# Kernel tuning notes

Measured on AMD Instinct MI355X. Metric: run time of the kernel, lower is better.

Reference implementation:

```python
"""One inference step (1 trunk layer) of a hybrid causal decoder with Hymba-style parallel head groups.

Layer: x -> x + W_out[ concat( dilated sliding-window attention (3 dilation groups, denominator-weighted),
                               short gated conv mixer ) ]( RMSNorm(x) )
        -> + squared-ReLU MLP( RMSNorm(.) ) ; final RMSNorm.  No positional encoding (NoPE).

Inputs:
  x_prompt        (BATCH, SEQ, D_MODEL)          positions 0..SEQ-1
  x_sample        (DEC_BATCH, DEC_SEQ, D_MODEL)  positions PAST_LEN..PAST_LEN+DEC_SEQ-1
  cache_kv_w128   (DEPTH, DEC_BATCH, min(128, PAST_LEN), 2, HEADS_PER_GROUP, HEAD_DIM)   last rows of K/V (group w=128,d=1)
  cache_kv_w512   (DEPTH, DEC_BATCH, min(512, PAST_LEN), 2, HEADS_PER_GROUP, HEAD_DIM)   (group w=512,d=4)
  cache_kv_w2048  (DEPTH, DEC_BATCH, min(2048, PAST_LEN), 2, HEADS_PER_GROUP, HEAD_DIM)  (group w=2048,d=16)
  state_conv      (DEPTH, DEC_BATCH, CONV_K-1, CONV_CH)  last (width-1) conv input rows (C * h)
  weights: norm_attn_g (DEPTH,D), w_in (DEPTH,D,IN_WIDTH), conv_w (DEPTH,CONV_K,CONV_CH), w_out (DEPTH,MIX_WIDTH,D),
           norm_mlp_g (DEPTH,D), w_up (DEPTH,D,D_FF), w_down (DEPTH,D_FF,D), norm_final_g (D,)

Output tuple:
  (y_prompt        (BATCH, SEQ, D_MODEL),
   y_sample        (DEC_BATCH, DEC_SEQ, D_MODEL),
   new_kv_w128_p   (DEPTH, BATCH, min(128, SEQ), 2, H, HD),
   new_kv_w512_p   (DEPTH, BATCH, min(512, SEQ), 2, H, HD),
   new_kv_w2048_p  (DEPTH, BATCH, min(2048, SEQ), 2, H, HD),
   new_conv_p      (DEPTH, BATCH, CONV_K-1, CONV_CH),
   new_kv_w128_s   (DEPTH, DEC_BATCH, min(128, PAST_LEN+DEC_SEQ), 2, H, HD),
   new_kv_w512_s   (DEPTH, DEC_BATCH, min(512, PAST_LEN+DEC_SEQ), 2, H, HD),
   new_kv_w2048_s  (DEPTH, DEC_BATCH, min(2048, PAST_LEN+DEC_SEQ), 2, H, HD),
   new_conv_s      (DEPTH, DEC_BATCH, CONV_K-1, CONV_CH))
"""
import jax, jax.numpy as jnp
from jax import lax

D_MODEL = 1024
BATCH = 8
SEQ = 8192
DEPTH = 1
DEC_BATCH = 128
DEC_SEQ = 8
PAST_LEN = 8192

WINDOWS = (128, 512, 2048)
DILATIONS = (1, 4, 16)
N_GROUPS = 3
HEADS_PER_GROUP = 4
HEAD_DIM = D_MODEL // 16
GROUP_WIDTH = HEADS_PER_GROUP * HEAD_DIM
ATTN_WIDTH = N_GROUPS * GROUP_WIDTH
CONV_CH = D_MODEL - ATTN_WIDTH
MIX_WIDTH = ATTN_WIDTH + CONV_CH
CONV_K = 3
IN_WIDTH = 3 * ATTN_WIDTH + 3 * CONV_CH
SPLITS = (ATTN_WIDTH, 2 * ATTN_WIDTH, 3 * ATTN_WIDTH,
          3 * ATTN_WIDTH + CONV_CH, 3 * ATTN_WIDTH + 2 * CONV_CH)
D_FF = 4 * D_MODEL
QBLOCK = 128
EPS = 1e-6


def rmsnorm(x, g):
    xf = x.astype(jnp.float32)
    y = xf * lax.rsqrt(jnp.mean(xf * xf, axis=-1, keepdims=True) + EPS)
    return (y * g.astype(jnp.float32)).astype(x.dtype)


def dilated_group_attn(q, k_ctx, v_ctx, q_idx, dilation, n_keys):
    """q: [B,T,H,HD]; k_ctx,v_ctx: [B,N,H,HD]; q_idx: [T] context index of each query.
    Each query reads context rows at distances 0, d, 2d, ..., n_keys-1 times d (gathered by stride).
    Returns output [B,T,H,HD] and log softmax denominator [B,T,H]."""
    idx = q_idx[:, None] - dilation * jnp.arange(n_keys, dtype=jnp.int32)[None, :]
    valid = idx >= 0
    idx = jnp.maximum(idx, 0)
    k_g = jnp.take(k_ctx, idx, axis=1)
    v_g = jnp.take(v_ctx, idx, axis=1)
    s = jnp.einsum("bthd,btkhd->bhtk", q, k_g).astype(jnp.float32) * (HEAD_DIM ** -0.5)
    s = jnp.where(valid[None, None], s, -jnp.inf)
    lse = jax.nn.logsumexp(s, axis=-1)
    p = jnp.exp(s - lse[..., None])
    o = jnp.einsum("bhtk,btkhd->bthd", p.astype(v_ctx.dtype), v_g)
    return o, jnp.transpose(lse, (0, 2, 1))


def attend_groups(q, k_ctxs, v_ctxs, q_idxs):
    """q: [B,T,G,H,HD]. Runs the three (window, dilation) groups and weights each head slot's
    group outputs by their softmax denominators (softmax over groups of log-denominators)."""
    b, t = q.shape[0], q.shape[1]
    outs, lses = [], []
    for g in range(N_GROUPS):
        o, lse = dilated_group_attn(q[:, :, g], k_ctxs[g], v_ctxs[g], q_idxs[g],
                                    DILATIONS[g], WINDOWS[g] // DILATIONS[g] + 1)
        outs.append(o)
        lses.append(lse)
    o = jnp.stack(outs, axis=2)
    lse = jnp.stack(lses, axis=2)
    alpha = jax.nn.softmax(lse, axis=2)
    return (o * alpha[..., None].astype(o.dtype)).reshape(b, t, ATTN_WIDTH)


def mixing_sublayer(xn, kv_pasts, conv_past, w_in, conv_w, w_out, blocked):
    """Parallel head groups: one combined input projection, attention groups + gated conv, one output projection."""
    b, t, _ = xn.shape
    proj = jnp.einsum("btd,de->bte", xn, w_in)
    q, k, v, gate_b, gate_c, h = jnp.split(proj, SPLITS, axis=-1)
    q = q.reshape(b, t, N_GROUPS, HEADS_PER_GROUP, HEAD_DIM)
    k = k.reshape(b, t, N_GROUPS, HEADS_PER_GROUP, HEAD_DIM)
    v = v.reshape(b, t, N_GROUPS, HEADS_PER_GROUP, HEAD_DIM)

    k_ctxs, v_ctxs, q_idxs, new_kv = [], [], [], []
    for g in range(N_GROUPS):
        kv_new = jnp.stack([k[:, :, g], v[:, :, g]], axis=2)
        if kv_pasts is None:
            ctx = kv_new
            base = 0
        else:
            ctx = jnp.concatenate([kv_pasts[g], kv_new], axis=1)
            base = kv_pasts[g].shape[1]
        n_ctx = ctx.shape[1]
        k_ctxs.append(ctx[:, :, 0])
        v_ctxs.append(ctx[:, :, 1])
        q_idxs.append(base + jnp.arange(t, dtype=jnp.int32))
        new_kv.append(ctx[:, n_ctx - min(WINDOWS[g], n_ctx):])

    if blocked:
        def block_fn(start):
            qb = lax.dynamic_slice_in_dim(q, start, QBLOCK, axis=1)
            idx = start + jnp.arange(QBLOCK, dtype=jnp.int32)
            return attend_groups(qb, k_ctxs, v_ctxs, [idx] * N_GROUPS)
        starts = jnp.arange(t // QBLOCK, dtype=jnp.int32) * QBLOCK
        attn = lax.map(block_fn, starts)
        attn = jnp.transpose(attn, (1, 0, 2, 3)).reshape(b, t, ATTN_WIDTH)
    else:
        attn = attend_groups(q, k_ctxs, v_ctxs, q_idxs)

    u = gate_c * h
    past = jnp.zeros((b, CONV_K - 1, CONV_CH), u.dtype) if conv_past is None else conv_past
    cctx = jnp.concatenate([past, u], axis=1)
    y = conv_w[0] * cctx[:, 0:t]
    for j in range(1, CONV_K):
        y = y + conv_w[j] * cctx[:, j:j + t]
    conv_out = gate_b * y
    new_conv = cctx[:, cctx.shape[1] - (CONV_K - 1):]

    mixed = jnp.concatenate([attn, conv_out], axis=-1)
    return jnp.einsum("bte,ed->btd", mixed, w_out), new_kv, new_conv


def squared_relu_mlp(x, w_up, w_down):
    hdn = jnp.square(jax.nn.relu(jnp.einsum("btd,df->btf", x, w_up)))
    return jnp.einsum("btf,fd->btd", hdn, w_down)


def run_trunk(x, kv_caches, conv_state, norm_attn_g, w_in, conv_w, w_out,
              norm_mlp_g, w_up, w_down, norm_final_g, blocked):
    new_kv = [[], [], []]
    new_conv = []
    for l in range(DEPTH):
        kv_pasts = None if kv_caches is None else [c[l] for c in kv_caches]
        cpast = None if conv_state is None else conv_state[l]
        mix, kv_l, conv_l = mixing_sublayer(rmsnorm(x, norm_attn_g[l]), kv_pasts, cpast,
                                            w_in[l], conv_w[l], w_out[l], blocked)
        x = x + mix
        x = x + squared_relu_mlp(rmsnorm(x, norm_mlp_g[l]), w_up[l], w_down[l])
        for g in range(N_GROUPS):
            new_kv[g].append(kv_l[g])
        new_conv.append(conv_l)
    y = rmsnorm(x, norm_final_g)
    return (y, jnp.stack(new_kv[0]), jnp.stack(new_kv[1]), jnp.stack(new_kv[2]), jnp.stack(new_conv))


def setup_inputs(seed: int = 0) -> dict:
    key = jax.random.key(seed)
    ks = jax.random.split(key, 16)
    f32 = jnp.float32
    lens = [min(w, PAST_LEN) for w in WINDOWS]
    return {
        "x_prompt": jax.random.normal(ks[0], (BATCH, SEQ, D_MODEL), f32),
        "x_sample": jax.random.normal(ks[1], (DEC_BATCH, DEC_SEQ, D_MODEL), f32),
        "cache_kv_w128": jax.random.normal(ks[2], (DEPTH, DEC_BATCH, lens[0], 2, HEADS_PER_GROUP, HEAD_DIM), f32),
        "cache_kv_w512": jax.random.normal(ks[3], (DEPTH, DEC_BATCH, lens[1], 2, HEADS_PER_GROUP, HEAD_DIM), f32),
        "cache_kv_w2048": jax.random.normal(ks[4], (DEPTH, DEC_BATCH, lens[2], 2, HEADS_PER_GROUP, HEAD_DIM), f32),
        "state_conv": 0.5 * jax.random.normal(ks[5], (DEPTH, DEC_BATCH, CONV_K - 1, CONV_CH), f32),
        "norm_attn_g": 1.0 + 0.02 * jax.random.normal(ks[6], (DEPTH, D_MODEL), f32),
        "w_in": jax.random.normal(ks[7], (DEPTH, D_MODEL, IN_WIDTH), f32) * D_MODEL ** -0.5,
        "conv_w": jax.random.normal(ks[8], (DEPTH, CONV_K, CONV_CH), f32) * CONV_K ** -0.5,
        "w_out": jax.random.normal(ks[9], (DEPTH, MIX_WIDTH, D_MODEL), f32) * MIX_WIDTH ** -0.5,
        "norm_mlp_g": 1.0 + 0.02 * jax.random.normal(ks[10], (DEPTH, D_MODEL), f32),
        "w_up": jax.random.normal(ks[11], (DEPTH, D_MODEL, D_FF), f32) * D_MODEL ** -0.5,
        "w_down": jax.random.normal(ks[12], (DEPTH, D_FF, D_MODEL), f32) * D_FF ** -0.5,
        "norm_final_g": 1.0 + 0.02 * jax.random.normal(ks[13], (D_MODEL,), f32),
    }


def reference(x_prompt, x_sample, cache_kv_w128, cache_kv_w512, cache_kv_w2048, state_conv,
              norm_attn_g, w_in, conv_w, w_out, norm_mlp_g, w_up, w_down, norm_final_g):
    y_prompt, kv128_p, kv512_p, kv2048_p, conv_p = run_trunk(
        x_prompt, None, None, norm_attn_g, w_in, conv_w, w_out,
        norm_mlp_g, w_up, w_down, norm_final_g, True)
    y_sample, kv128_s, kv512_s, kv2048_s, conv_s = run_trunk(
        x_sample, [cache_kv_w128, cache_kv_w512, cache_kv_w2048], state_conv,
        norm_attn_g, w_in, conv_w, w_out, norm_mlp_g, w_up, w_down, norm_final_g, False)
    return (y_prompt, y_sample, kv128_p, kv512_p, kv2048_p, conv_p,
            kv128_s, kv512_s, kv2048_s, conv_s)
```

## Files before the change

### kernel.hip

```cpp
#include <hip/hip_runtime.h>
#include <cstdio>
#include <cstdint>
#include <hip/hip_cooperative_groups.h>
namespace cg = cooperative_groups;
namespace pg8 {
#define PG8_LAS __attribute__((address_space(3)))
typedef unsigned short bf16_t;
typedef short bf16x8 __attribute__((ext_vector_type(8)));
typedef float f32x4 __attribute__((ext_vector_type(4)));
typedef unsigned u32x4 __attribute__((ext_vector_type(4)));
constexpr int BM = 256, BK = 64, HALF = 128, HTB = HALF * BK * 2  , STAGE_BYTES = 8 * HTB, NXCD = 8, WGM = 8;

__host__ __device__ __forceinline__ int lds_byte(int r, int c) { const int st = (r >> 4) * 2 + (c >> 5), rr = r & 15, cc = c & 31, ob = rr * 64 + cc * 2; return st * 1024 + (ob ^ (((ob >> 9) & 1) << 5)); }
__host__ __device__ __forceinline__ void stage_rc(int b, int& R, int& C) { const int st = b / 1024, sb = b % 1024, swz = sb ^ (((sb >> 9) & 1) << 5); R = (st >> 1) * 16 + swz / 64; C = (st & 1) * 32 + (swz % 64) / 2; }
__host__ __device__ __forceinline__ int perm32(int rho) { const int n = rho >> 4, i = rho & 15; return 8 * (i >> 2) + 4 * n + (i & 3); }

struct Unit { int pm, pn; };
struct Gemm { const bf16_t* A; const bf16_t* Bt; int M, N, K; };

struct StaticOrder {
    int nM, nN, nwg, G, c;
    __host__ __device__ void init(int M, int N, int G_, int c_) { nM = M / BM; nN = N / BM; nwg = nM * nN; G = G_; c = c_; }
    __host__ __device__ bool next(int i, Unit& u) const {
        const long L = (long)i * G + c; if (L >= nwg) return false;
        int wgid = (int)L; { const int q = nwg / NXCD, r = nwg % NXCD, xcd = wgid % NXCD, off = wgid / NXCD; wgid = (xcd < r ? xcd * (q + 1) : r * (q + 1) + (xcd - r) * q) + off; }
        const int nig = WGM * nN, gid = wgid / nig, fm = gid * WGM, gsz = (nM - fm) < WGM ? (nM - fm) : WGM;
        u.pm = fm + ((wgid % nig) % gsz); u.pn = (wgid % nig) / gsz; return true;
    }
    __device__ __forceinline__ void a_ready(const Unit&) const {}
    __device__ __forceinline__ void done(const Unit&) const {}
};

__device__ __forceinline__ unsigned cvt_pk_bf16(float lo, float hi) { unsigned r; asm volatile("v_cvt_pk_bf16_f32 %0, %1, %2" : "=v"(r) : "v"(lo), "v"(hi)); return r; }
typedef float f32x2 __attribute__((ext_vector_type(2)));
template <int MODE> struct EpiScaleBf16 {
    static constexpr bool PERM = true, AFTER_DRAIN = false;
    bf16_t* O; int ldc; const float* rs; float eps;
    __device__ __forceinline__ void operator()(const f32x4 (&acc)[2][2][4][2], const Unit& u, int wr, int wc, int fr, int fq) const {
        const int row0 = u.pm * BM + wr * 64 + fr; const int col0 = u.pn * BM + wc * 32 + 8 * fq;
#pragma unroll
        for (int ai = 0; ai < 2; ++ai)
#pragma unroll
            for (int m = 0; m < 4; ++m) { const int row = row0 + ai * HALF + m * 16; float sc;
                if (MODE == 0) sc = rs[row];
                else { const f32x4* p = (const f32x4*)(rs + (size_t)row * 16); const f32x4 a = p[0], b = p[1], c = p[2], d = p[3];
                    const float ss = ((a[0] + a[1]) + (a[2] + a[3])) + ((b[0] + b[1]) + (b[2] + b[3])) + ((c[0] + c[1]) + (c[2] + c[3])) + ((d[0] + d[1]) + (d[2] + d[3]));
                    sc = __builtin_amdgcn_rsqf(ss * (1.0f / 1024.0f) + eps); }
                bf16_t* rowp = O + (size_t)row * ldc + col0;
#pragma unroll
                for (int bj = 0; bj < 2; ++bj) { f32x4 v0 = acc[ai][bj][m][0] * sc, v1 = acc[ai][bj][m][1] * sc;
                    if (MODE == 1) {
#pragma unroll
                        for (int e = 0; e < 4; ++e) { const float x0 = fmaxf(v0[e], 0.f), x1 = fmaxf(v1[e], 0.f); v0[e] = x0 * x0; v1[e] = x1 * x1; } }
                    u32x4 w; w.x = cvt_pk_bf16(v0[0], v0[1]); w.y = cvt_pk_bf16(v0[2], v0[3]); w.z = cvt_pk_bf16(v1[0], v1[1]); w.w = cvt_pk_bf16(v1[2], v1[3]);
                    *(u32x4*)(rowp + bj * HALF) = w; } }
    }
};
template <bool WB> struct EpiRes {
    static constexpr bool PERM = false, AFTER_DRAIN = false;
    const float* base0; const float* base1; int split_row; float* out; bf16_t* xb; float* stats;
    __device__ __forceinline__ void operator()(const f32x4 (&acc)[2][2][4][2], const Unit& u, int wr, int wc, int fr, int fq) const {
        typedef unsigned u32x2v __attribute__((ext_vector_type(2)));
        const int col0 = u.pn * BM + wc * 32 + 4 * fq; const int rt0 = u.pm * BM;
        const float* base = rt0 < split_row ? base0 : base1; const int rsub = rt0 < split_row ? 0 : split_row;
#pragma unroll
        for (int ai = 0; ai < 2; ++ai)
#pragma unroll
            for (int m = 0; m < 4; ++m) { const int r = rt0 + ai * HALF + wr * 64 + m * 16 + fr; const size_t off = (size_t)r * 1024 + col0, offb = (size_t)(r - rsub) * 1024 + col0; float ss = 0.f;
#pragma unroll
                for (int bj = 0; bj < 2; ++bj)
#pragma unroll
                    for (int n = 0; n < 2; ++n) { const f32x4 bs = *(const f32x4*)(base + offb + bj * HALF + n * 16); const f32x4 o = bs + acc[ai][bj][m][n];
                        *(f32x4*)(out + off + bj * HALF + n * 16) = o;
                        if (WB) { u32x2v w; w.x = cvt_pk_bf16(o[0], o[1]); w.y = cvt_pk_bf16(o[2], o[3]); *(u32x2v*)(xb + off + bj * HALF + n * 16) = w; }
                        ss += (o[0] * o[0] + o[1] * o[1]) + (o[2] * o[2] + o[3] * o[3]); }
                ss += __shfl_xor(ss, 16); ss += __shfl_xor(ss, 32);
                if (fq == 0) stats[(size_t)r * 16 + u.pn * 4 + wc] = ss;
                if (m & 1) asm volatile("" ::: "memory"); }
    }
};

template <class Epi, class Sched, bool ALIGN_EPI = false, bool SP2 = false>
__device__ __forceinline__ void gemm_phase(PG8_LAS unsigned char* lds, const Gemm g, const Sched& S, const Epi& E) {
    const int tid = threadIdx.x, wid = __builtin_amdgcn_readfirstlane(tid >> 6), lane = tid & 63, wr = wid >> 2, wc = wid & 3, fr = lane & 15, fq = lane >> 4;
    const int K = g.K, nt = K / BK;
    unsigned voffA[2], voffB[2];
#pragma unroll
    for (int i = 0; i < 2; ++i) { int R, C; stage_rc(tid * 16 + i * 8192, R, C); const int Rb = Epi::PERM ? ((R & ~31) + perm32(R & 31)) : R;
        voffA[i] = (unsigned)(R * K + C) * 2u; voffB[i] = (unsigned)(Rb * K + C) * 2u; }
    const size_t kstep = (size_t)(BK * 2);
    const size_t hstep = (size_t)HALF * K * 2;
    const size_t tstep = 2 * hstep;
    const unsigned ldsw = (unsigned)wid * 1024u;
    const int aoff = lds_byte(wr * 64 + fr, fq * 8), boff = lds_byte(wc * 32 + fr, fq * 8);
#define PG8_SA(b, h) (((b) * 2 + (h)) * HTB)
#define PG8_SB(b, h) ((4 + (b) * 2 + (h)) * HTB)
#define PG8_STAGE(bufoff, gbase, voff) do { _Pragma("unroll") for (int _i = 0; _i < 2; ++_i) \
        __builtin_amdgcn_global_load_lds((const unsigned*)((const char*)(gbase) + (voff)[_i]), (PG8_LAS unsigned*)(lds + (bufoff) + ldsw + _i * 8192), 16, 0, 0); } while (0)
#define PG8_LDA(dst, b, h) do { _Pragma("unroll") for (int m = 0; m < 4; ++m) _Pragma("unroll") for (int k = 0; k < 2; ++k) dst[m][k] = *(const PG8_LAS bf16x8*)(lds + PG8_SA(b, h) + aoff + m * 2048 + k * 1024); } while (0)
#define PG8_LDB(dst, b, h) do { _Pragma("unroll") for (int n = 0; n < 2; ++n) _Pragma("unroll") for (int k = 0; k < 2; ++k) dst[n][k] = *(const PG8_LAS bf16x8*)(lds + PG8_SB(b, h) + boff + n * 2048 + k * 1024); } while (0)
#define PG8_MMA(ai, bj, At, Bt) do { __builtin_amdgcn_s_setprio(1); _Pragma("unroll") for (int m = 0; m < 4; ++m) _Pragma("unroll") for (int n = 0; n < 2; ++n) _Pragma("unroll") for (int k = 0; k < 2; ++k) \
        acc[ai][bj][m][n] = __builtin_amdgcn_mfma_f32_16x16x32_bf16(Bt[n][k], At[m][k], acc[ai][bj][m][n], 0, 0, 0); __builtin_amdgcn_s_setprio(0); } while (0)
#define PG8_WAIT_V(n) asm volatile("s_waitcnt vmcnt(" #n ")" ::: "memory")
#define PG8_WAIT_L(n) asm volatile("s_waitcnt lgkmcnt(" #n ")" ::: "memory")
#define PG8_BAR __builtin_amdgcn_s_barrier()
#define PG8_SCHED __builtin_amdgcn_sched_barrier(0)
    Unit cur, nxt; int ui = 0;
    if (!S.next(0, cur)) return;
    f32x4 acc[2][2][4][2];
#pragma unroll
    for (int a = 0; a < 2; ++a)
#pragma unroll
        for (int b = 0; b < 2; ++b)
#pragma unroll
            for (int m = 0; m < 4; ++m)
#pragma unroll
                for (int n = 0; n < 2; ++n) acc[a][b][m][n] = (f32x4){0.f, 0.f, 0.f, 0.f};
    bf16x8 At[4][2], B0[2][2], B1[2][2];
    const char* cA = (const char*)g.A + (size_t)cur.pm * tstep; const char* cB = (const char*)g.Bt + (size_t)cur.pn * tstep;
    S.a_ready(cur);
    if constexpr (SP2) {
        PG8_STAGE(PG8_SB(0, 0), cB, voffB); PG8_STAGE(PG8_SB(0, 1), cB + hstep, voffB); PG8_STAGE(PG8_SA(0, 0), cA, voffA); PG8_STAGE(PG8_SA(0, 1), cA + hstep, voffA);
        if (wr == 1) PG8_BAR;
        PG8_WAIT_V(2); PG8_BAR;
        PG8_STAGE(PG8_SB(1, 0), cB + kstep, voffB); PG8_STAGE(PG8_SA(1, 0), cA + kstep, voffA); PG8_STAGE(PG8_SB(1, 1), cB + hstep + kstep, voffB);
        PG8_WAIT_V(6); PG8_BAR;
    } else {
        PG8_STAGE(PG8_SB(0, 0), cB, voffB); PG8_STAGE(PG8_SA(0, 0), cA, voffA); PG8_STAGE(PG8_SB(0, 1), cB + hstep, voffB); PG8_STAGE(PG8_SA(0, 1), cA + hstep, voffA);
        if (wr == 1) PG8_BAR;
        PG8_WAIT_V(4); PG8_BAR;
        PG8_STAGE(PG8_SB(1, 0), cB + kstep, voffB); PG8_STAGE(PG8_SA(1, 0), cA + kstep, voffA); PG8_STAGE(PG8_SB(1, 1), cB + hstep + kstep, voffB);
        PG8_WAIT_V(6); PG8_BAR;
    }
    for (;;) {
        const bool has_next = S.next(ui + 1, nxt);
        const char* nA = has_next ? (const char*)g.A + (size_t)nxt.pm * tstep : cA; const char* nB = has_next ? (const char*)g.Bt + (size_t)nxt.pn * tstep : cB;
        for (int t = 0; t < nt; t += 2) {
            const bool last = (t == nt - 2);
            const char* a1 = cA + (size_t)(t + 1) * kstep;
            const char* a2 = last ? nA : cA + (size_t)(t + 2) * kstep; const char* b2 = last ? nB : cB + (size_t)(t + 2) * kstep;
            const char* a3 = a2 + kstep; const char* b3 = b2 + kstep;
            if (last && has_next) S.a_ready(nxt);
            if constexpr (SP2) {
            PG8_LDB(B0, 0, 0); PG8_LDB(B1, 0, 1); PG8_SCHED; PG8_LDA(At, 0, 0); PG8_STAGE(PG8_SA(1, 1), a1 + hstep, voffA);
            PG8_WAIT_V(8); PG8_WAIT_L(0); PG8_BAR; PG8_MMA(0, 0, At, B0); PG8_MMA(0, 1, At, B1); PG8_BAR; PG8_SCHED;
            PG8_LDA(At, 0, 1); PG8_STAGE(PG8_SB(0, 0), b2, voffB); PG8_STAGE(PG8_SB(0, 1), b2 + hstep, voffB); PG8_STAGE(PG8_SA(0, 0), a2, voffA);
            PG8_WAIT_V(8); PG8_WAIT_L(0); PG8_BAR; PG8_MMA(1, 0, At, B0); PG8_MMA(1, 1, At, B1); PG8_BAR; PG8_SCHED;
            PG8_LDB(B0, 1, 0); PG8_LDB(B1, 1, 1); PG8_SCHED; PG8_LDA(At, 1, 0); PG8_STAGE(PG8_SA(0, 1), a2 + hstep, voffA);
            PG8_WAIT_V(8); PG8_WAIT_L(0); PG8_BAR; PG8_MMA(0, 0, At, B0); PG8_MMA(0, 1, At, B1); PG8_BAR; PG8_SCHED;
            PG8_LDA(At, 1, 1); PG8_STAGE(PG8_SB(1, 0), b3, voffB); PG8_STAGE(PG8_SB(1, 1), b3 + hstep, voffB); PG8_STAGE(PG8_SA(1, 0), a3, voffA);
            PG8_WAIT_V(8); PG8_WAIT_L(0); PG8_BAR; PG8_MMA(1, 0, At, B0); PG8_MMA(1, 1, At, B1); PG8_BAR; PG8_SCHED;
            } else {
            PG8_LDB(B0, 0, 0); PG8_SCHED; PG8_LDA(At, 0, 0); PG8_STAGE(PG8_SA(1, 1), a1 + hstep, voffA);
            PG8_WAIT_L(8); PG8_BAR; PG8_WAIT_L(0); PG8_MMA(0, 0, At, B0); PG8_BAR; PG8_SCHED;
            PG8_LDB(B1, 0, 1); PG8_STAGE(PG8_SB(0, 0), b2, voffB);
            PG8_BAR; PG8_WAIT_L(0); PG8_MMA(0, 1, At, B1); PG8_BAR;
            PG8_LDA(At, 0, 1); PG8_STAGE(PG8_SA(0, 0), a2, voffA);
            PG8_BAR; PG8_WAIT_L(0); PG8_MMA(1, 0, At, B0); PG8_BAR; PG8_SCHED;
            PG8_STAGE(PG8_SB(0, 1), b2 + hstep, voffB);
            PG8_WAIT_V(6); PG8_BAR; PG8_MMA(1, 1, At, B1); PG8_BAR;
            PG8_LDB(B0, 1, 0); PG8_SCHED; PG8_LDA(At, 1, 0); PG8_STAGE(PG8_SA(0, 1), a2 + hstep, voffA);
            PG8_WAIT_L(8); PG8_BAR; PG8_WAIT_L(0); PG8_MMA(0, 0, At, B0); PG8_BAR; PG8_SCHED;
            PG8_LDB(B1, 1, 1); PG8_STAGE(PG8_SB(1, 0), b3, voffB);
            PG8_BAR; PG8_WAIT_L(0); PG8_MMA(0, 1, At, B1); PG8_BAR;
            PG8_LDA(At, 1, 1); PG8_STAGE(PG8_SA(1, 0), a3, voffA);
            PG8_BAR; PG8_WAIT_L(0); PG8_MMA(1, 0, At, B0); PG8_BAR; PG8_SCHED;
            PG8_STAGE(PG8_SB(1, 1), b3 + hstep, voffB);
            PG8_WAIT_V(6); PG8_BAR; PG8_MMA(1, 1, At, B1); PG8_BAR;
            }
        }
        if constexpr (ALIGN_EPI) { if (wr == 0) PG8_BAR; }
        if constexpr (!Epi::AFTER_DRAIN) { E(acc, cur, wr, wc, fr, fq); S.done(cur); }
        if (!has_next) break;
#pragma unroll
        for (int a = 0; a < 2; ++a)
#pragma unroll
            for (int b = 0; b < 2; ++b)
#pragma unroll
                for (int m = 0; m < 4; ++m)
#pragma unroll
                    for (int n = 0; n < 2; ++n) acc[a][b][m][n] = (f32x4){0.f, 0.f, 0.f, 0.f};
        cur = nxt; cA = nA; cB = nB; ++ui;
        if constexpr (ALIGN_EPI) { if (wr == 1) PG8_BAR; }
    }
    PG8_WAIT_V(0);
    if constexpr (!ALIGN_EPI) { if (wr == 0) PG8_BAR; }
    PG8_BAR;
    if constexpr (Epi::AFTER_DRAIN) { E.fused(acc, cur, wr, wc, fr, fq, lds, wid, lane); S.done(cur); }
#undef PG8_SA
#undef PG8_SB
#undef PG8_STAGE
#undef PG8_LDA
#undef PG8_LDB
#undef PG8_MMA
#undef PG8_WAIT_V
#undef PG8_WAIT_L
#undef PG8_BAR
#undef PG8_SCHED
}
}
#ifndef PG8_SP2
#define PG8_SP2 true
#endif
#ifndef PG8_ALIGN
#define PG8_ALIGN true
#endif
#ifndef MK_N_LAUNCHES
#define MK_N_LAUNCHES 1
#endif

constexpr int D = 1024, FF = 4096, NIN = 3072;
constexpr int MP = 8 * 8192, MS = 128 * 8, M = MP + MS;
constexpr int TP = 8192;
constexpr float EPS = 1e-6f;
constexpr int NWAVES = 8;
#define GAS __attribute__((address_space(1)))
#define LAS __attribute__((address_space(3)))
typedef unsigned short bf16;
typedef unsigned v4u __attribute__((ext_vector_type(4)));
typedef unsigned v2u __attribute__((ext_vector_type(2)));
typedef float f32x4 __attribute__((ext_vector_type(4)));
typedef short bf16x8 __attribute__((ext_vector_type(8)));
typedef short s16x4 __attribute__((ext_vector_type(4)));
typedef float f32x16 __attribute__((ext_vector_type(16)));

constexpr size_t MiB = 1u << 20;
constexpr size_t WS_WIN = 0, WS_WOUT = 6 * MiB, WS_WUP = 8 * MiB, WS_WDN = 16 * MiB;
constexpr size_t WS_RSTD0 = 24 * MiB;
constexpr size_t WS_ST1 = 25 * MiB, WS_ST2 = 30 * MiB;
constexpr size_t WS_LSE = 35 * MiB;
constexpr size_t WS_XB = 40 * MiB;
constexpr size_t WS_PROJ = 172 * MiB;
constexpr size_t WS_MIX = 564 * MiB;
constexpr size_t WS_HB = 696 * MiB;
constexpr size_t WS_END = 1220 * MiB;
static_assert(WS_XB + (size_t)M * D * 2 <= WS_PROJ && WS_PROJ + (size_t)M * NIN * 2 <= WS_MIX && WS_MIX + (size_t)M * D * 2 <= WS_HB && WS_HB + (size_t)M * FF * 2 <= WS_END, "d_ws map");
static_assert(WS_ST1 + (size_t)M * 64 <= WS_ST2 && WS_ST2 + (size_t)M * 64 <= WS_LSE && WS_LSE + (size_t)M * 48 <= WS_XB, "d_ws map 2");

constexpr size_t O_Y = 0;
constexpr size_t O_KVP0 = (size_t)M * D;
constexpr size_t O_KVP1 = O_KVP0 + 8ull * 128 * 512;
constexpr size_t O_KVP2 = O_KVP1 + 8ull * 512 * 512;
constexpr size_t O_CVP = O_KVP2 + 8ull * 2048 * 512;
constexpr size_t O_KVS0 = O_CVP + 8ull * 2 * 256;
constexpr size_t O_KVS1 = O_KVS0 + 128ull * 128 * 512;
constexpr size_t O_KVS2 = O_KVS1 + 128ull * 512 * 512;
constexpr size_t O_CVS = O_KVS2 + 128ull * 2048 * 512;
constexpr size_t O_END = O_CVS + 128ull * 2 * 256;

constexpr int LDS_BYTES = 147456;

__device__ __forceinline__ unsigned f2bf(float f) { unsigned u = __builtin_bit_cast(unsigned, f); return (u + 0x7fffu + ((u >> 16) & 1u)) >> 16; }
__device__ __forceinline__ unsigned pk2(float lo, float hi) { return f2bf(lo) | (f2bf(hi) << 16); }
__device__ __forceinline__ float bflo(unsigned w) { return __builtin_bit_cast(float, w << 16); }
__device__ __forceinline__ float bfhi(unsigned w) { return __builtin_bit_cast(float, w & 0xffff0000u); }
__device__ __forceinline__ float wave_sum(float v) {
#pragma unroll
    for (int o = 1; o < 64; o <<= 1) v += __shfl_xor(v, o);
    return v;
}

__device__ __forceinline__ const float* pick3(int g, const float* a, const float* b, const float* c) { return g == 0 ? a : (g == 1 ? b : c); }
struct Frame {
    LAS unsigned char* lds;
    int tid, lane, wave, vcu, G;
    const float *xp, *xs, *c0, *c1, *c2, *sconv, *g_attn, *w_in, *conv_w, *w_out, *g_mlp, *w_up, *w_down, *g_fin;
    float* out;
    bf16 *Win_t, *Wout_t, *Wup_t, *Wdn_t, *XB, *PROJ, *MIX, *HB;
    float *RSTD0, *ST1, *ST2, *LSE;
};

__device__ __forceinline__ void p0_transpose_item(const float* W, const float* gk, int K, int N, bf16* WT, LAS float* scr, int item, int lane) {
    const int nblk = N / 32, kb = item / nblk, nb = item % nblk, k0 = 64 * kb, n0 = 32 * nb;
#pragma unroll 8
    for (int i = 0; i < 32; ++i) { const int kk = 2 * i + (lane >> 5); float v = W[(size_t)(k0 + kk) * N + n0 + (lane & 31)]; if (gk) v *= gk[k0 + kk]; scr[kk * 33 + (lane & 31)] = v; }
    asm volatile("s_waitcnt lgkmcnt(0)" ::: "memory");
    const int c = lane & 7;
#pragma unroll
    for (int j = 0; j < 4; ++j) { const int n = (lane >> 3) + 8 * j; const LAS float* s = scr + (8 * c) * 33 + n;
        v4u o; o.x = pk2(s[0 * 33], s[1 * 33]); o.y = pk2(s[2 * 33], s[3 * 33]); o.z = pk2(s[4 * 33], s[5 * 33]); o.w = pk2(s[6 * 33], s[7 * 33]);
        *(v4u*)(WT + (size_t)(n0 + n) * K + k0 + 8 * c) = o; }
    asm volatile("s_waitcnt lgkmcnt(0)" ::: "memory");
}
__device__ __forceinline__ void p0_prologue(Frame& F) {
    LAS float* scr = (LAS float*)(F.lds + F.wave * 16384);
    const int gw = F.vcu * NWAVES + F.wave, NGW = F.G * NWAVES;
    constexpr int I_IN = (D / 64) * (NIN / 32), I_O = (D / 64) * (D / 32), I_UP = (D / 64) * (FF / 32), I_DN = (FF / 64) * (D / 32);
    constexpr int NITEMS = I_IN + I_O + I_UP + I_DN;
    for (int it = gw; it < NITEMS; it += NGW) {
// ... 103 lines not shown
    const float* cache = pick3(g, F.c0, F.c1, F.c2);
    const size_t qrow = (size_t)MP + b * 8 + t;
    f32x4 q; { const v2u w = *(const v2u*)(F.PROJ + qrow * NIN + g * 256 + h * 64 + 4 * c); q = (f32x4){bflo(w.x), bfhi(w.x), bflo(w.y), bfhi(w.y)}; }
    float sc[33];
#pragma unroll
    for (int i0 = 0; i0 < 33; i0 += 11) {
        f32x4 kv[11];
#pragma unroll
        for (int i = 0; i < 11; ++i) { int j = 4 * (i0 + i) + rg; j = j > 128 ? 128 : j; kv[i] = kv_fetch(cache, F.PROJ, W, b, W + t - d * j, 0, g, h, c); }
#pragma unroll
        for (int i = 0; i < 11; ++i) { float p = (kv[i][0] * q[0] + kv[i][1] * q[1]) + (kv[i][2] * q[2] + kv[i][3] * q[3]);
            p += __shfl_xor(p, 1); p += __shfl_xor(p, 2); p += __shfl_xor(p, 4); p += __shfl_xor(p, 8);
            const int j = 4 * (i0 + i) + rg; sc[i0 + i] = j <= 128 ? p * C2 : -INFINITY; }
    }
    float mx = sc[0];
#pragma unroll
    for (int i = 1; i < 33; ++i) mx = fmaxf(mx, sc[i]);
    mx = fmaxf(mx, __shfl_xor(mx, 16)); mx = fmaxf(mx, __shfl_xor(mx, 32));
    float l = 0.f;
#pragma unroll
    for (int i = 0; i < 33; ++i) { sc[i] = __builtin_amdgcn_exp2f(sc[i] - mx); l += sc[i]; }
    l += __shfl_xor(l, 16); l += __shfl_xor(l, 32);
    f32x4 o = {0.f, 0.f, 0.f, 0.f};
#pragma unroll
    for (int i0 = 0; i0 < 33; i0 += 11) {
        f32x4 kv[11];
#pragma unroll
        for (int i = 0; i < 11; ++i) { int j = 4 * (i0 + i) + rg; j = j > 128 ? 128 : j; kv[i] = kv_fetch(cache, F.PROJ, W, b, W + t - d * j, 1, g, h, c); }
#pragma unroll
        for (int i = 0; i < 11; ++i) o += kv[i] * sc[i0 + i];
    }
#pragma unroll
    for (int e = 0; e < 4; ++e) { float v = o[e]; v += __shfl_xor(v, 16); v += __shfl_xor(v, 32); o[e] = v; }
    const float li = 1.0f / l;
    if (rg == 0) { v2u w; w.x = pk2(o[0] * li, o[1] * li); w.y = pk2(o[2] * li, o[3] * li); *(v2u*)(F.MIX + qrow * D + g * 256 + h * 64 + 4 * c) = w; }
    if (lane == 0) F.LSE[qrow * 12 + g * 4 + h] = mx + __builtin_amdgcn_logf(l);
}
}

__device__ __forceinline__ void unpack8(const v4u w, float (&f)[8]) { f[0] = bflo(w.x); f[1] = bfhi(w.x); f[2] = bflo(w.y); f[3] = bfhi(w.y); f[4] = bflo(w.z); f[5] = bfhi(w.z); f[6] = bflo(w.w); f[7] = bfhi(w.w); }
__device__ __forceinline__ void conv_u(const bf16* proj, size_t row, int ch, float (&u)[8]) {
    float cf[8], hf[8]; unpack8(*(const v4u*)(proj + row * NIN + 2560 + 8 * ch), cf); unpack8(*(const v4u*)(proj + row * NIN + 2816 + 8 * ch), hf);
#pragma unroll
    for (int e = 0; e < 8; ++e) u[e] = cf[e] * hf[e];
}
__device__ __forceinline__ void ld8f(const float* p, float (&u)[8]) { const f32x4 a = *(const f32x4*)p, b = *(const f32x4*)(p + 4); u[0] = a[0]; u[1] = a[1]; u[2] = a[2]; u[3] = a[3]; u[4] = b[0]; u[5] = b[1]; u[6] = b[2]; u[7] = b[3]; }

__device__ __forceinline__ void p2_mixers(Frame& F) {
    const int gt = F.vcu * (NWAVES * 64) + F.tid, NGT = F.G * NWAVES * 64;
    for (int u = F.vcu; u < 8 * 12 * 32; u += F.G) {
        const int sub = u & 31, bgh = u >> 5, h = bgh & 3, g = (bgh >> 2) % 3, b = bgh / 12;
        const int cpc = 32 >> (2 * g), r = sub / cpc, c = sub % cpc;
        att::prompt_unit(F.PROJ, F.MIX, F.LSE, F.lds, b, g, h, r, c);
    }
    for (int task = F.vcu * NWAVES + F.wave; task < 128 * 12 * 8; task += F.G * NWAVES) att::sample_task(F, task);
    for (int it = gt; it < M * 32; it += NGT) {
        const int row = it >> 5, ch = it & 31;
        int t, b; const bool smp = row >= MP; if (smp) { const int rs = row - MP; b = rs >> 3; t = rs & 7; } else { b = row >> 13; t = row & (TP - 1); }
        float u0[8], u1[8], u2[8], bg[8], w0[8], w1[8], w2[8];
        conv_u(F.PROJ, row, ch, u0);
        if (t >= 1) conv_u(F.PROJ, row - 1, ch, u1); else if (smp) ld8f(F.sconv + ((size_t)b * 2 + 1) * 256 + 8 * ch, u1); else {
#pragma unroll
            for (int e = 0; e < 8; ++e) u1[e] = 0.f; }
        if (t >= 2) conv_u(F.PROJ, row - 2, ch, u2); else if (smp) ld8f(F.sconv + ((size_t)b * 2 + t) * 256 + 8 * ch, u2); else {
#pragma unroll
            for (int e = 0; e < 8; ++e) u2[e] = 0.f; }
        unpack8(*(const v4u*)(F.PROJ + (size_t)row * NIN + 2304 + 8 * ch), bg);
        ld8f(F.conv_w + 8 * ch, w0); ld8f(F.conv_w + 256 + 8 * ch, w1); ld8f(F.conv_w + 512 + 8 * ch, w2);
        float y[8];
#pragma unroll
        for (int e = 0; e < 8; ++e) y[e] = bg[e] * (w0[e] * u2[e] + w1[e] * u1[e] + w2[e] * u0[e]);
        v4u o; o.x = pk2(y[0], y[1]); o.y = pk2(y[2], y[3]); o.z = pk2(y[4], y[5]); o.w = pk2(y[6], y[7]);
        *(v4u*)(F.MIX + (size_t)row * D + 768 + 8 * ch) = o;
    }
    for (int g = 0; g < 3; ++g) {
        const int W = 128 << (2 * g); float* dst = F.out + (g == 0 ? O_KVP0 : (g == 1 ? O_KVP1 : O_KVP2));
        for (int it = gt; it < 8 * W * 64; it += NGT) { const int ch = it & 31, sel = (it >> 5) & 1, br = it >> 6, rr = br % W, b = br / W;
            float f[8]; unpack8(*(const v4u*)(F.PROJ + ((size_t)b * TP + TP - W + rr) * NIN + 768 + sel * 768 + g * 256 + 8 * ch), f);
            float* o = dst + (size_t)it * 8; *(f32x4*)o = (f32x4){f[0], f[1], f[2], f[3]}; *(f32x4*)(o + 4) = (f32x4){f[4], f[5], f[6], f[7]}; }
        float* dsts = F.out + (g == 0 ? O_KVS0 : (g == 1 ? O_KVS1 : O_KVS2));
        for (int it = gt; it < 128 * 8 * 64; it += NGT) { const int ch = it & 31, sel = (it >> 5) & 1, bt = it >> 6, t = bt & 7, b = bt >> 3;
            float f[8]; unpack8(*(const v4u*)(F.PROJ + ((size_t)MP + b * 8 + t) * NIN + 768 + sel * 768 + g * 256 + 8 * ch), f);
            float* o = dsts + (((size_t)b * W + (W - 8 + t)) * 2 + sel) * 256 + 8 * ch; *(f32x4*)o = (f32x4){f[0], f[1], f[2], f[3]}; *(f32x4*)(o + 4) = (f32x4){f[4], f[5], f[6], f[7]}; }
        const float* src = pick3(g, F.c0, F.c1, F.c2);
        const int per_b = (W - 8) * 128;
        const int total = 128 * per_b;
#pragma unroll 4
        for (int it = gt; it < total; it += NGT) { const int b = it / per_b, k = it - b * per_b;
            const f32x4 v = __builtin_nontemporal_load((const f32x4*)(src + ((size_t)b * W + 8) * 512) + k);
            __builtin_nontemporal_store(v, (f32x4*)(dsts + (size_t)b * W * 512) + k); }
    }
    for (int it = gt; it < 8 * 2 * 32; it += NGT) { const int ch = it & 31, j = (it >> 5) & 1, b = it >> 6; float u[8]; conv_u(F.PROJ, (size_t)b * TP + TP - 2 + j, ch, u);
        float* o = F.out + O_CVP + (size_t)it * 8; *(f32x4*)o = (f32x4){u[0], u[1], u[2], u[3]}; *(f32x4*)(o + 4) = (f32x4){u[4], u[5], u[6], u[7]}; }
    for (int it = gt; it < 128 * 2 * 32; it += NGT) { const int ch = it & 31, j = (it >> 5) & 1, b = it >> 6; float u[8]; conv_u(F.PROJ, (size_t)MP + b * 8 + 6 + j, ch, u);
        float* o = F.out + O_CVS + (size_t)it * 8; *(f32x4*)o = (f32x4){u[0], u[1], u[2], u[3]}; *(f32x4*)(o + 4) = (f32x4){u[4], u[5], u[6], u[7]}; }
}
__device__ __forceinline__ void p2b_alpha(Frame& F) {
    const int gt = F.vcu * (NWAVES * 64) + F.tid, NGT = F.G * NWAVES * 64;
    for (int it = gt; it < M * 32; it += NGT) { const int row = it >> 5, h = (it >> 3) & 3, ch = it & 7;
        const float l0 = F.LSE[(size_t)row * 12 + h], l1 = F.LSE[(size_t)row * 12 + 4 + h], l2 = F.LSE[(size_t)row * 12 + 8 + h];
        const float mx = fmaxf(l0, fmaxf(l1, l2)); const float e0 = __builtin_amdgcn_exp2f(l0 - mx), e1 = __builtin_amdgcn_exp2f(l1 - mx), e2 = __builtin_amdgcn_exp2f(l2 - mx);
        const float inv = 1.0f / (e0 + e1 + e2); const float al[3] = {e0 * inv, e1 * inv, e2 * inv};
#pragma unroll
        for (int g = 0; g < 3; ++g) { v4u* p = (v4u*)(F.MIX + (size_t)row * D + g * 256 + h * 64 + 8 * ch); float f[8]; unpack8(*p, f);
            v4u o; o.x = pk2(f[0] * al[g], f[1] * al[g]); o.y = pk2(f[2] * al[g], f[3] * al[g]); o.z = pk2(f[4] * al[g], f[5] * al[g]); o.w = pk2(f[6] * al[g], f[7] * al[g]); *p = o; }
    }
}
__device__ __forceinline__ void p6_final(Frame& F) {
    const int gw = F.vcu * NWAVES + F.wave, NGW = F.G * NWAVES;
    f32x4 gf[4];
#pragma unroll
    for (int j = 0; j < 4; ++j) gf[j] = ((const f32x4*)F.g_fin)[F.lane + 64 * j];
    for (int m = gw; m < M; m += NGW) {
        const float sp = F.lane < 16 ? F.ST2[(size_t)m * 16 + F.lane] : 0.f;
        float ss = sp; ss += __shfl_xor(ss, 1); ss += __shfl_xor(ss, 2); ss += __shfl_xor(ss, 4); ss += __shfl_xor(ss, 8);
        ss = __shfl(ss, 0);
        const float rstd = __builtin_amdgcn_rsqf(ss * (1.0f / D) + EPS);
        f32x4* xr = (f32x4*)(F.out + (size_t)m * D) + F.lane;
#pragma unroll
        for (int j = 0; j < 4; ++j) { const f32x4 v = xr[64 * j]; xr[64 * j] = v * rstd * gf[j]; }
    }
}

struct Args { const float* in[14]; float* out; unsigned char* ws; int ph_lo, ph_hi; };
__global__ void __launch_bounds__(NWAVES * 64, 2) mega_fwd(Args args) {
    extern __shared__ __attribute__((aligned(16))) unsigned char lds[];
    cg::grid_group grid = cg::this_grid();
    Frame F;
    F.lds = (LAS unsigned char*)lds;
    F.tid = threadIdx.x; F.lane = F.tid & 63; F.wave = __builtin_amdgcn_readfirstlane(F.tid >> 6);
    F.G = gridDim.x; { const int bx = blockIdx.x; F.vcu = (F.G % 8 == 0) ? (bx % 8) * (F.G / 8) + bx / 8 : bx; }
    unsigned char* ws = args.ws;
    F.xp = args.in[0]; F.xs = args.in[1]; F.c0 = args.in[2]; F.c1 = args.in[3]; F.c2 = args.in[4]; F.sconv = args.in[5]; F.g_attn = args.in[6]; F.w_in = args.in[7];
    F.conv_w = args.in[8]; F.w_out = args.in[9]; F.g_mlp = args.in[10]; F.w_up = args.in[11]; F.w_down = args.in[12]; F.g_fin = args.in[13]; F.out = args.out;
    F.Win_t = (bf16*)(ws + WS_WIN); F.Wout_t = (bf16*)(ws + WS_WOUT); F.Wup_t = (bf16*)(ws + WS_WUP); F.Wdn_t = (bf16*)(ws + WS_WDN);
    F.XB = (bf16*)(ws + WS_XB); F.PROJ = (bf16*)(ws + WS_PROJ); F.MIX = (bf16*)(ws + WS_MIX); F.HB = (bf16*)(ws + WS_HB);
    F.RSTD0 = (float*)(ws + WS_RSTD0); F.ST1 = (float*)(ws + WS_ST1); F.ST2 = (float*)(ws + WS_ST2); F.LSE = (float*)(ws + WS_LSE);
    const int lo = args.ph_lo, hi = args.ph_hi;
#define IN(k) (lo <= (k) && (k) < hi)
#define SEAM(k) do { if (IN(k) && IN((k) + 1)) grid.sync(); } while (0)

    if (IN(0)) p0_prologue(F);
    SEAM(0);
    if (IN(1)) {
        pg8::Gemm g{F.XB, F.Win_t, M, NIN, D}; pg8::StaticOrder S; S.init(M, NIN, F.G, (int)blockIdx.x);
        pg8::EpiScaleBf16<0> E{F.PROJ, NIN, F.RSTD0, EPS};
        pg8::gemm_phase<pg8::EpiScaleBf16<0>, pg8::StaticOrder, PG8_ALIGN, PG8_SP2>(F.lds, g, S, E);
    }
    SEAM(1);
    if (IN(2)) p2_mixers(F);
    SEAM(2);
    if (IN(3)) p2b_alpha(F);
    SEAM(3);
    if (IN(4)) {
        pg8::Gemm g{F.MIX, F.Wout_t, M, D, D}; pg8::StaticOrder S; S.init(M, D, F.G, (int)blockIdx.x);
        pg8::EpiRes<true> E{F.xp, F.xs, MP, F.out, F.XB, F.ST1};
        pg8::gemm_phase<pg8::EpiRes<true>, pg8::StaticOrder, PG8_ALIGN, PG8_SP2>(F.lds, g, S, E);
    }
    SEAM(4);
    if (IN(5)) {
        pg8::Gemm g{F.XB, F.Wup_t, M, FF, D}; pg8::StaticOrder S; S.init(M, FF, F.G, (int)blockIdx.x);
        pg8::EpiScaleBf16<1> E{F.HB, FF, F.ST1, EPS};
        pg8::gemm_phase<pg8::EpiScaleBf16<1>, pg8::StaticOrder, PG8_ALIGN, PG8_SP2>(F.lds, g, S, E);
    }
    SEAM(5);
    if (IN(6)) {
        pg8::Gemm g{F.HB, F.Wdn_t, M, D, FF}; pg8::StaticOrder S; S.init(M, D, F.G, (int)blockIdx.x);
        pg8::EpiRes<false> E{F.out, F.out, 1 << 30, F.out, nullptr, F.ST2};
        pg8::gemm_phase<pg8::EpiRes<false>, pg8::StaticOrder, PG8_ALIGN, PG8_SP2>(F.lds, g, S, E);
    }
    SEAM(6);
    if (IN(7)) p6_final(F);
#undef IN
#undef SEAM
}

extern "C" void kernel_launch(void* const* d_in, const int* in_sizes, int n_in, void* d_out, int out_size, void* d_ws, size_t ws_size, hipStream_t stream) {
    static int grid = 0;
    if (grid == 0) {
        if (n_in != 14 || in_sizes[0] != MP * D || (size_t)out_size != O_END || ws_size < WS_END) { fprintf(stderr, "kernel_launch: unexpected shapes (n_in %d, in0 %d, out %d, ws %zu); nothing launched\n", n_in, n_in > 0 ? in_sizes[0] : -1, out_size, ws_size); grid = -1; return; }
        int dev = 0, cus = 0, per_cu = 0;
        if (hipGetDevice(&dev) != hipSuccess || hipDeviceGetAttribute(&cus, hipDeviceAttributeMultiprocessorCount, dev) != hipSuccess) { grid = -1; return; }
        if (hipFuncSetAttribute((const void*)mega_fwd, hipFuncAttributeMaxDynamicSharedMemorySize, LDS_BYTES) != hipSuccess) { fprintf(stderr, "kernel_launch: hipFuncSetAttribute failed\n"); grid = -1; return; }
        if (hipOccupancyMaxActiveBlocksPerMultiprocessor(&per_cu, (const void*)mega_fwd, NWAVES * 64, LDS_BYTES) != hipSuccess || per_cu < 1) { fprintf(stderr, "kernel_launch: occupancy query failed (%d)\n", per_cu); (void)hipGetLastError(); grid = -1; return; }
        grid = cus;
    }
    if (grid < 0) return;
    Args a{};
    for (int i = 0; i < 14; ++i) a.in[i] = (const float*)d_in[i];
    a.out = (float*)d_out; a.ws = (unsigned char*)d_ws;
    if (MK_N_LAUNCHES == 1) {
        a.ph_lo = 0; a.ph_hi = 8;
        void* kargs[] = {&a};
        const hipError_t e = hipLaunchCooperativeKernel((const void*)mega_fwd, dim3(grid), dim3(NWAVES * 64), kargs, LDS_BYTES, stream);
        if (e != hipSuccess) fprintf(stderr, "kernel_launch: cooperative launch failed: %s (grid %d)\n", hipGetErrorString(e), grid);
    } else {
        for (int p = 0; p < 8; ++p) { a.ph_lo = p; a.ph_hi = p + 1; hipLaunchKernelGGL(mega_fwd, dim3(grid), dim3(NWAVES * 64), LDS_BYTES, stream, a); }
    }
}
```

Measured before the change: 2.724 ms.

## Move decode KV cache copy into GEMM epilogues, batch per-row scale loads

Removes the bulk copy of sample KV caches (past rows) from the mixer phase and distributes it as chunked buffer loads and stores issued inside the epilogues of the input projection and MLP-up GEMMs. Each tile copies two chunks, with loads issued before the epilogue math and stores after, so the copy overlaps compute-bound GEMM work instead of running as a separate memory-bound loop. The MODE-1 RMS scale is now computed by each lane reading one quarter of the partial sums and reducing across lanes with shuffles, and all eight row scales are loaded up front. It adds register pressure to the epilogue, and the chunk count must match the tile counts exactly. It also adds PROBE_REP repetition hooks that are disabled by default.

```diff
diff --git a/kernel.hip b/kernel.hip
--- a/kernel.hip
+++ b/kernel.hip
@@ -15,7 +15,7 @@
 __host__ __device__ __forceinline__ void stage_rc(int b, int& R, int& C) { const int st = b / 1024, sb = b % 1024, swz = sb ^ (((sb >> 9) & 1) << 5); R = (st >> 1) * 16 + swz / 64; C = (st & 1) * 32 + (swz % 64) / 2; }
 __host__ __device__ __forceinline__ int perm32(int rho) { const int n = rho >> 4, i = rho & 15; return 8 * (i >> 2) + 4 * n + (i & 3); }
 
-struct Unit { int pm, pn; };
+struct Unit { int pm, pn, lin; };
 struct Gemm { const bf16_t* A; const bf16_t* Bt; int M, N, K; };
 
 struct StaticOrder {
@@ -25,7 +25,7 @@
         const long L = (long)i * G + c; if (L >= nwg) return false;
         int wgid = (int)L; { const int q = nwg / NXCD, r = nwg % NXCD, xcd = wgid % NXCD, off = wgid / NXCD; wgid = (xcd < r ? xcd * (q + 1) : r * (q + 1) + (xcd - r) * q) + off; }
         const int nig = WGM * nN, gid = wgid / nig, fm = gid * WGM, gsz = (nM - fm) < WGM ? (nM - fm) : WGM;
-        u.pm = fm + ((wgid % nig) % gsz); u.pn = (wgid % nig) / gsz; return true;
+        u.pm = fm + ((wgid % nig) % gsz); u.pn = (wgid % nig) / gsz; u.lin = (int)L; return true;
     }
     __device__ __forceinline__ void a_ready(const Unit&) const {}
     __device__ __forceinline__ void done(const Unit&) const {}
@@ -33,27 +33,59 @@
 
 __device__ __forceinline__ unsigned cvt_pk_bf16(float lo, float hi) { unsigned r; asm volatile("v_cvt_pk_bf16_f32 %0, %1, %2" : "=v"(r) : "v"(lo), "v"(hi)); return r; }
 typedef float f32x2 __attribute__((ext_vector_type(2)));
+constexpr int NCP = 6, CP_CHUNK = 512 * NCP;
+constexpr int CP_C0 = 128 * 5, CP_C1 = 128 * 21, CP_C2 = 128 * 85, CP_NCHUNK = CP_C0 + CP_C1 + CP_C2;
+struct CopyJob { const float *s0, *s1, *s2; float *d0, *d1, *d2; int base; };
+__device__ __forceinline__ void cp_chunk(const CopyJob& cj, int chunk, const float*& sp, float*& dp, int& so, int& dof) {
+    chunk = chunk >= CP_NCHUNK ? CP_NCHUNK - 1 : chunk;
+    if (chunk < CP_C0) { const int b = chunk / 5, k = (chunk - b * 5) * CP_CHUNK; sp = cj.s0; dp = cj.d0; so = ((b * 128 + 8) * 128 + k) * 16; dof = (b * 128 * 128 + k) * 16; }
+    else if (chunk < CP_C0 + CP_C1) { const int i = chunk - CP_C0, b = i / 21, k = (i - b * 21) * CP_CHUNK; sp = cj.s1; dp = cj.d1; so = ((b * 512 + 8) * 128 + k) * 16; dof = (b * 512 * 128 + k) * 16; }
+    else { const int i = chunk - CP_C0 - CP_C1, b = i / 85, k = (i - b * 85) * CP_CHUNK; sp = cj.s2; dp = cj.d2; so = ((b * 2048 + 8) * 128 + k) * 16; dof = (b * 2048 * 128 + k) * 16; }
+}
 template <int MODE> struct EpiScaleBf16 {
     static constexpr bool PERM = true, AFTER_DRAIN = false;
-    bf16_t* O; int ldc; const float* rs; float eps;
+    bf16_t* O; int ldc; const float* rs; float eps; CopyJob cj;
     __device__ __forceinline__ void operator()(const f32x4 (&acc)[2][2][4][2], const Unit& u, int wr, int wc, int fr, int fq) const {
         const int row0 = u.pm * BM + wr * 64 + fr; const int col0 = u.pn * BM + wc * 32 + 8 * fq;
+        float sc[8];
+        if (MODE == 0) {
+#pragma unroll
+            for (int i = 0; i < 8; ++i) sc[i] = rs[row0 + (i >> 2) * HALF + (i & 3) * 16];
+        } else {
+            f32x4 pv[8];
+#pragma unroll
+            for (int i = 0; i < 8; ++i) pv[i] = *(const f32x4*)(rs + (size_t)(row0 + (i >> 2) * HALF + (i & 3) * 16) * 16 + 4 * fq);
+#pragma unroll
+            for (int i = 0; i < 8; ++i) { float ss = (pv[i][0] + pv[i][1]) + (pv[i][2] + pv[i][3]); ss += __shfl_xor(ss, 16); ss += __shfl_xor(ss, 32);
+                sc[i] = __builtin_amdgcn_rsqf(ss * (1.0f / 1024.0f) + eps); }
+        }
+        u32x4 cpa[NCP], cpb[NCP]; const float *spa, *spb; float *dpa, *dpb; int soa, sob, doa, dob;
+        { const int ch = __builtin_amdgcn_readfirstlane(2 * (cj.base + u.lin)); cp_chunk(cj, ch, spa, dpa, soa, doa); cp_chunk(cj, ch + 1, spb, dpb, sob, dob); }
+        const int toff = threadIdx.x * 16;
+        { const __amdgpu_buffer_rsrc_t ra = __builtin_amdgcn_make_buffer_rsrc((void*)spa, 0, 0x7fffffff, 0x00020000), rb = __builtin_amdgcn_make_buffer_rsrc((void*)spb, 0, 0x7fffffff, 0x00020000);
+#pragma unroll
+          for (int j = 0; j < NCP; ++j) cpa[j] = __builtin_amdgcn_raw_buffer_load_b128(ra, toff, soa + j * 8192, 0);
+#pragma unroll
+          for (int j = 0; j < NCP; ++j) cpb[j] = __builtin_amdgcn_raw_buffer_load_b128(rb, toff, sob + j * 8192, 0); }
+        asm volatile("" ::: "memory");
 #pragma unroll
         for (int ai = 0; ai < 2; ++ai)
 #pragma unroll
-            for (int m = 0; m < 4; ++m) { const int row = row0 + ai * HALF + m * 16; float sc;
-                if (MODE == 0) sc = rs[row];
-                else { const f32x4* p = (const f32x4*)(rs + (size_t)row * 16); const f32x4 a = p[0], b = p[1], c = p[2], d = p[3];
-                    const float ss = ((a[0] + a[1]) + (a[2] + a[3])) + ((b[0] + b[1]) + (b[2] + b[3])) + ((c[0] + c[1]) + (c[2] + c[3])) + ((d[0] + d[1]) + (d[2] + d[3]));
-                    sc = __builtin_amdgcn_rsqf(ss * (1.0f / 1024.0f) + eps); }
+            for (int m = 0; m < 4; ++m) { const int row = row0 + ai * HALF + m * 16; const float s1 = sc[ai * 4 + m];
                 bf16_t* rowp = O + (size_t)row * ldc + col0;
 #pragma unroll
-                for (int bj = 0; bj < 2; ++bj) { f32x4 v0 = acc[ai][bj][m][0] * sc, v1 = acc[ai][bj][m][1] * sc;
+                for (int bj = 0; bj < 2; ++bj) { f32x4 v0 = acc[ai][bj][m][0] * s1, v1 = acc[ai][bj][m][1] * s1;
                     if (MODE == 1) {
 #pragma unroll
                         for (int e = 0; e < 4; ++e) { const float x0 = fmaxf(v0[e], 0.f), x1 = fmaxf(v1[e], 0.f); v0[e] = x0 * x0; v1[e] = x1 * x1; } }
                     u32x4 w; w.x = cvt_pk_bf16(v0[0], v0[1]); w.y = cvt_pk_bf16(v0[2], v0[3]); w.z = cvt_pk_bf16(v1[0], v1[1]); w.w = cvt_pk_bf16(v1[2], v1[3]);
                     *(u32x4*)(rowp + bj * HALF) = w; } }
+        asm volatile("" ::: "memory");
+        { const __amdgpu_buffer_rsrc_t ra = __builtin_amdgcn_make_buffer_rsrc((void*)dpa, 0, 0x7fffffff, 0x00020000), rb = __builtin_amdgcn_make_buffer_rsrc((void*)dpb, 0, 0x7fffffff, 0x00020000);
+#pragma unroll
+          for (int j = 0; j < NCP; ++j) __builtin_amdgcn_raw_buffer_store_b128(cpa[j], ra, toff, doa + j * 8192, 0);
+#pragma unroll
+          for (int j = 0; j < NCP; ++j) __builtin_amdgcn_raw_buffer_store_b128(cpb[j], rb, toff, dob + j * 8192, 0); }
     }
 };
 template <bool WB> struct EpiRes {
@@ -205,6 +237,9 @@
 #ifndef PG8_ALIGN
 #define PG8_ALIGN true
 #endif
+#ifndef PROBE_REP
+#define PROBE_REP -1
+#endif
 #ifndef MK_N_LAUNCHES
 #define MK_N_LAUNCHES 1
 #endif
@@ -474,13 +509,6 @@
         for (int it = gt; it < 128 * 8 * 64; it += NGT) { const int ch = it & 31, sel = (it >> 5) & 1, bt = it >> 6, t = bt & 7, b = bt >> 3;
             float f[8]; unpack8(*(const v4u*)(F.PROJ + ((size_t)MP + b * 8 + t) * NIN + 768 + sel * 768 + g * 256 + 8 * ch), f);
             float* o = dsts + (((size_t)b * W + (W - 8 + t)) * 2 + sel) * 256 + 8 * ch; *(f32x4*)o = (f32x4){f[0], f[1], f[2], f[3]}; *(f32x4*)(o + 4) = (f32x4){f[4], f[5], f[6], f[7]}; }
-        const float* src = pick3(g, F.c0, F.c1, F.c2);
-        const int per_b = (W - 8) * 128;
-        const int total = 128 * per_b;
-#pragma unroll 4
-        for (int it = gt; it < total; it += NGT) { const int b = it / per_b, k = it - b * per_b;
-            const f32x4 v = __builtin_nontemporal_load((const f32x4*)(src + ((size_t)b * W + 8) * 512) + k);
-            __builtin_nontemporal_store(v, (f32x4*)(dsts + (size_t)b * W * 512) + k); }
     }
     for (int it = gt; it < 8 * 2 * 32; it += NGT) { const int ch = it & 31, j = (it >> 5) & 1, b = it >> 6; float u[8]; conv_u(F.PROJ, (size_t)b * TP + TP - 2 + j, ch, u);
         float* o = F.out + O_CVP + (size_t)it * 8; *(f32x4*)o = (f32x4){u[0], u[1], u[2], u[3]}; *(f32x4*)(o + 4) = (f32x4){u[4], u[5], u[6], u[7]}; }
@@ -532,15 +560,16 @@
 #define IN(k) (lo <= (k) && (k) < hi)
 #define SEAM(k) do { if (IN(k) && IN((k) + 1)) grid.sync(); } while (0)
 
-    if (IN(0)) p0_prologue(F);
+    if (IN(0)) { p0_prologue(F); if (PROBE_REP == 0) p0_prologue(F); }
     SEAM(0);
     if (IN(1)) {
         pg8::Gemm g{F.XB, F.Win_t, M, NIN, D}; pg8::StaticOrder S; S.init(M, NIN, F.G, (int)blockIdx.x);
-        pg8::EpiScaleBf16<0> E{F.PROJ, NIN, F.RSTD0, EPS};
+        pg8::EpiScaleBf16<0> E{F.PROJ, NIN, F.RSTD0, EPS, pg8::CopyJob{F.c0, F.c1, F.c2, F.out + O_KVS0, F.out + O_KVS1, F.out + O_KVS2, 0}};
         pg8::gemm_phase<pg8::EpiScaleBf16<0>, pg8::StaticOrder, PG8_ALIGN, PG8_SP2>(F.lds, g, S, E);
+        if (PROBE_REP == 1) { __syncthreads(); pg8::gemm_phase<pg8::EpiScaleBf16<0>, pg8::StaticOrder, PG8_ALIGN, PG8_SP2>(F.lds, g, S, E); }
     }
     SEAM(1);
-    if (IN(2)) p2_mixers(F);
+    if (IN(2)) { p2_mixers(F); if (PROBE_REP == 2) { __syncthreads(); p2_mixers(F); } }
     SEAM(2);
     if (IN(3)) p2b_alpha(F);
     SEAM(3);
@@ -552,7 +581,7 @@
     SEAM(4);
     if (IN(5)) {
         pg8::Gemm g{F.XB, F.Wup_t, M, FF, D}; pg8::StaticOrder S; S.init(M, FF, F.G, (int)blockIdx.x);
-        pg8::EpiScaleBf16<1> E{F.HB, FF, F.ST1, EPS};
+        pg8::EpiScaleBf16<1> E{F.HB, FF, F.ST1, EPS, pg8::CopyJob{F.c0, F.c1, F.c2, F.out + O_KVS0, F.out + O_KVS1, F.out + O_KVS2, (M / 256) * (NIN / 256)}};
         pg8::gemm_phase<pg8::EpiScaleBf16<1>, pg8::StaticOrder, PG8_ALIGN, PG8_SP2>(F.lds, g, S, E);
     }
     SEAM(5);
```

New measurement: 2.579 ms. -5.3%, faster.
